# Performance work log

Measured on AMD Instinct MI355X. Metric: run time of the kernel, lower is better.

The kernel has to match this reference:

```python
"""Two layers of a hybrid autoregressive decoder trunk.

Layer i uses token mixer (i mod 2): layer 0 is a causal multi-scale pooling mixer
(PoolFormer style), layer 1 is MoBA block-sparse attention with learned top-k block
choice and a T5 relative-position bias. Every mixer is followed by a dense squared-ReLU
MLP. Every sub-layer is pre-RMSNorm, adaLN-modulated (shift, scale, gate) by a
per-sequence conditioning vector c, and added to the residual stream. A final RMSNorm
is applied at the end.

Inputs:  x (BATCH, SEQ, D_MODEL) float32, c (BATCH, D_MODEL) float32, plus parameters.
Output:  (BATCH, SEQ, D_MODEL).
"""
import math
import jax, jax.numpy as jnp
from jax import lax

D_MODEL = 1024
BATCH = 4
SEQ = 8192
DEPTH = 2

N_MIXERS = 2
N_POOL_LAYERS = (DEPTH + 1) // 2
N_MOBA_LAYERS = DEPTH // 2
POOL_WINDOWS = (2, 4, 8, 16)
N_POOL_GROUPS = len(POOL_WINDOWS)
POOL_GROUP = D_MODEL // N_POOL_GROUPS
HEAD_DIM = 64
N_HEADS = D_MODEL // HEAD_DIM
MOBA_BLOCK = 256
MOBA_TOPK = 3
Q_CHUNK = 128
NUM_BUCKETS = 32
MAX_DISTANCE = 1024
D_FF = 4 * D_MODEL
EPS = 1e-6


def rmsnorm(x, g):
    xf = x.astype(jnp.float32)
    y = xf * lax.rsqrt(jnp.mean(xf * xf, axis=-1, keepdims=True) + EPS)
    return (y * g.astype(jnp.float32)).astype(x.dtype)


def modulate(h, shift, scale):
    return h * (1 + scale[:, None, :]) + shift[:, None, :]


def t5_bucket(dist):
    """Causal (unidirectional) T5 bucket of a non-negative int32 distance."""
    max_exact = NUM_BUCKETS // 2
    nf = jnp.maximum(dist, 1).astype(jnp.float32)
    large = max_exact + (jnp.log(nf / max_exact) / math.log(MAX_DISTANCE / max_exact)
                         * (NUM_BUCKETS - max_exact)).astype(jnp.int32)
    large = jnp.minimum(large, NUM_BUCKETS - 1)
    return jnp.where(dist < max_exact, dist, large)


def pool_mixer(h, w_pool, pool_scale):
    """Causal multi-scale pooling: per channel group g, trailing mean over POOL_WINDOWS[g]
    positions (count excludes positions before the sequence start) minus the token,
    then a per-group linear map and a per-channel scale."""
    B, S, D = h.shape
    hf = h.astype(jnp.float32)
    cs = jnp.concatenate([jnp.zeros((B, 1, D), jnp.float32), jnp.cumsum(hf, axis=1)], axis=1)
    t = jnp.arange(S)
    groups = []
    for g, w in enumerate(POOL_WINDOWS):
        sl = slice(g * POOL_GROUP, (g + 1) * POOL_GROUP)
        cs_g = cs[:, :, sl]
        lo = jnp.maximum(t + 1 - w, 0)
        win_sum = cs_g[:, 1:] - jnp.take(cs_g, lo, axis=1)
        cnt = jnp.minimum(t + 1, w).astype(jnp.float32)[None, :, None]
        groups.append(win_sum / cnt - hf[:, :, sl])
    pooled = jnp.stack(groups, axis=2)
    y = jnp.einsum('bsgi,gio->bsgo', pooled, w_pool.astype(jnp.float32)).reshape(B, S, D)
    return (y * pool_scale.astype(jnp.float32)).astype(h.dtype)


def moba_attention(h, w_qkv, w_o, rel_bias):
    """MoBA: per head, each query scores every fully-past key block by q . mean(k_block),
    keeps the top min(3, #past blocks) plus its own block (causal inside), and attends
    over the gathered blocks' keys/values with a T5 relative-position bias."""
    B, S, D = h.shape
    H, Dh, BL = N_HEADS, HEAD_DIM, MOBA_BLOCK
    qkv = h @ w_qkv
    q, k, v = jnp.split(qkv, 3, axis=-1)
    q = q.reshape(B, S, H, Dh).transpose(0, 2, 1, 3)
    k = k.reshape(B, S, H, Dh).transpose(0, 2, 1, 3)
    v = v.reshape(B, S, H, Dh).transpose(0, 2, 1, 3)
    nb = -(-S // BL)
    pad = nb * BL - S
    kb = jnp.pad(k, ((0, 0), (0, 0), (0, pad), (0, 0))).reshape(B, H, nb, BL, Dh)
    vb = jnp.pad(v, ((0, 0), (0, 0), (0, pad), (0, 0))).reshape(B, H, nb, BL, Dh)
    kmean = jnp.mean(kb.astype(jnp.float32), axis=3)
    top = min(MOBA_TOPK, nb - 1)
    scale = HEAD_DIM ** -0.5
    rb = rel_bias.astype(jnp.float32)
    rbT = rb.T
    bi = jnp.arange(B)[:, None, None]
    hi = jnp.arange(H)[None, :, None]
    hi4 = jnp.arange(H)[None, :, None, None]
    n_chunks = S // Q_CHUNK

    def chunk_fn(ci):
        s0 = ci * Q_CHUNK
        qf = lax.dynamic_slice_in_dim(q, s0, Q_CHUNK, axis=2).astype(jnp.float32)
        tq = s0 + jnp.arange(Q_CHUNK)
        own = s0 // BL
        k_own = lax.dynamic_index_in_dim(kb, own, axis=2, keepdims=False)
        v_own = lax.dynamic_index_in_dim(vb, own, axis=2, keepdims=False)
        dist_own = tq[:, None] - (own * BL + jnp.arange(BL))[None, :]
        bias_own = rb[t5_bucket(jnp.maximum(dist_own, 0))].transpose(2, 0, 1)[None]
        logit_own = jnp.einsum('bhqd,bhkd->bhqk', qf, k_own.astype(jnp.float32)) * scale + bias_own
        logit_own = jnp.where((dist_own >= 0)[None, None], logit_own, -jnp.inf)
        logits = []
        sel = []
        if top > 0:
            gate = jnp.einsum('bhqd,bhnd->bhqn', qf, kmean)
            past = jnp.arange(nb) < own
            gate = jnp.where(past[None, None, None], gate, -jnp.inf)
            _, idx = lax.top_k(gate, top)
            for r in range(top):
                idx_r = idx[..., r]
                k_sel = kb[bi, hi, idx_r]
                kpos = idx_r[..., None] * BL + jnp.arange(BL)
                dist = tq[None, None, :, None] - kpos
                bias_r = rbT[hi4, t5_bucket(jnp.maximum(dist, 0))]
                lg = jnp.einsum('bhqd,bhqkd->bhqk', qf, k_sel.astype(jnp.float32)) * scale + bias_r
                lg = jnp.where((idx_r < own)[..., None], lg, -jnp.inf)
                logits.append(lg)
                sel.append(idx_r)
        logits.append(logit_own)
        p = jax.nn.softmax(jnp.concatenate(logits, axis=-1), axis=-1)
        out = jnp.einsum('bhqk,bhkd->bhqd', p[..., top * BL:], v_own.astype(jnp.float32))
        for r in range(top):
            v_sel = vb[bi, hi, sel[r]]
            out = out + jnp.einsum('bhqk,bhqkd->bhqd', p[..., r * BL:(r + 1) * BL],
                                   v_sel.astype(jnp.float32))
        return out.astype(h.dtype)

    o = lax.map(chunk_fn, jnp.arange(n_chunks))
    o = o.transpose(1, 0, 3, 2, 4).reshape(B, S, D)
    return o @ w_o


def squared_relu_mlp(h, w_up, w_down):
    a = jax.nn.relu(h @ w_up)
    return (a * a) @ w_down


def setup_inputs(seed: int = 0) -> dict:
    key = jax.random.key(seed)
    ks = jax.random.split(key, 16)
    f32 = jnp.float32
    D = D_MODEL
    nrm = lambda k, shape, s: jax.random.normal(k, shape, f32) * s
    return {
        "x": nrm(ks[0], (BATCH, SEQ, D), 1.0),
        "c": nrm(ks[1], (BATCH, D), 1.0),
        "rel_bias": nrm(ks[2], (NUM_BUCKETS, N_HEADS), 0.5),
        "w_mod": nrm(ks[3], (DEPTH, D, 6 * D), 0.5 * D ** -0.5),
        "b_mod": nrm(ks[4], (DEPTH, 6 * D), 0.02),
        "norm_mix": 1.0 + nrm(ks[5], (DEPTH, D), 0.02),
        "norm_mlp": 1.0 + nrm(ks[6], (DEPTH, D), 0.02),
        "w_pool": nrm(ks[7], (N_POOL_LAYERS, N_POOL_GROUPS, POOL_GROUP, POOL_GROUP), POOL_GROUP ** -0.5),
        "pool_scale": 1.0 + nrm(ks[8], (N_POOL_LAYERS, D), 0.05),
        "w_qkv": nrm(ks[9], (N_MOBA_LAYERS, D, 3 * D), D ** -0.5),
        "w_o": nrm(ks[10], (N_MOBA_LAYERS, D, D), D ** -0.5),
        "w_up": nrm(ks[11], (DEPTH, D, D_FF), D ** -0.5),
        "w_down": nrm(ks[12], (DEPTH, D_FF, D), D_FF ** -0.5),
        "norm_final": 1.0 + nrm(ks[13], (D,), 0.02),
    }


def reference(x, c, rel_bias, w_mod, b_mod, norm_mix, norm_mlp, w_pool, pool_scale,
              w_qkv, w_o, w_up, w_down, norm_final):
    c_act = jax.nn.silu(c)
    for i in range(DEPTH):
        mod = c_act @ w_mod[i] + b_mod[i]
        sh1, sc1, g1, sh2, sc2, g2 = jnp.split(mod, 6, axis=-1)
        h = modulate(rmsnorm(x, norm_mix[i]), sh1, sc1)
        if i % N_MIXERS == 0:
            y = pool_mixer(h, w_pool[i // N_MIXERS], pool_scale[i // N_MIXERS])
        else:
            y = moba_attention(h, w_qkv[i // N_MIXERS], w_o[i // N_MIXERS], rel_bias)
        x = x + g1[:, None, :] * y
        h = modulate(rmsnorm(x, norm_mlp[i]), sh2, sc2)
        x = x + g2[:, None, :] * squared_relu_mlp(h, w_up[i], w_down[i])
    return rmsnorm(x, norm_final)
```

## Files before the change

### kernel.hip

```cpp
#include <hip/hip_runtime.h>
#include <utility>
#include <cstdio>
#include <cstdint>

__device__ __forceinline__ float shx(float v, int m, int lane) { return __builtin_bit_cast(float, __builtin_amdgcn_ds_bpermute((lane ^ m) << 2, __builtin_bit_cast(int, v))); }
__device__ __forceinline__ unsigned shup(unsigned v, int o, int lane) { return (unsigned)__builtin_amdgcn_ds_bpermute(((lane - o) & 63) << 2, (int)v); }
__device__ __forceinline__ size_t hm_off(size_t row, int b, int h) { return (row + (size_t)(15 * b + h) * 8192) * 64; }
__device__ __forceinline__ int lane_id() { unsigned z = 0u; asm volatile("" : "+s"(z)); return (int)__builtin_amdgcn_mbcnt_hi(~0u, __builtin_amdgcn_mbcnt_lo(~0u, z)); }

namespace pg8 {
#define PG8_LAS __attribute__((address_space(3)))
#define PG8_GAS __attribute__((address_space(1)))
typedef unsigned short bf16_t;
typedef short bf16x8 __attribute__((ext_vector_type(8)));
typedef float f32x4 __attribute__((ext_vector_type(4)));
typedef unsigned u32x4 __attribute__((ext_vector_type(4)));
constexpr int BM = 256, BK = 64, HALF = 128, HTB = HALF * BK * 2, STAGE_BYTES = 8 * HTB, NXCD = 8, WGM = 8;

__host__ __device__ __forceinline__ int lds_byte(int r, int c) { const int st = (r >> 4) * 2 + (c >> 5), rr = r & 15, cc = c & 31, ob = rr * 64 + cc * 2; return st * 1024 + (ob ^ (((ob >> 9) & 1) << 5)); }
__host__ __device__ __forceinline__ void stage_rc(int b, int& R, int& C) { const int st = b / 1024, sb = b % 1024, swz = sb ^ (((sb >> 9) & 1) << 5); R = (st >> 1) * 16 + swz / 64; C = (st & 1) * 32 + (swz % 64) / 2; }
__host__ __device__ __forceinline__ int perm32(int rho) { const int n = rho >> 4, i = rho & 15; return 8 * (i >> 2) + 4 * n + (i & 3); }

struct Unit { int pm, pn; };
struct Gemm { const PG8_GAS bf16_t* A; const PG8_GAS bf16_t* Bt; int M, N, K, lda, a_pn_off, a_tileb; };
// ... 578 lines not shown
__device__ __forceinline__ void build_lut(LAS unsigned char* lds, const GAS float* rel_bias, int h, int tid) {
    for (int i = tid; i < LUTN; i += NWAVES * 64) ((LAS float*)(lds + L_LUT))[i] = (i <= 2047) ? rel_bias[t5_bucket(2047 - i) * NH + h] * LOG2E : 0.f;
}
__device__ __forceinline__ void qk_tile(f32x16& p0, f32x16& p1, lds_cptr Kt, const bf16x8* qr, const f32x16& cinit, int r32, int hi) {
    lds_cptr kb = Kt + hi * 1024 + r32 * 16;
#pragma unroll
    for (int d0 = 0; d0 < 4; ++d0) {
        const bf16x8 b0 = *(LAS const bf16x8*)(kb + d0 * 2048), b1 = *(LAS const bf16x8*)(kb + d0 * 2048 + 512);
        if (d0 == 0) { p0 = __builtin_amdgcn_mfma_f32_32x32x16_bf16(b0, qr[0], cinit, 0, 0, 0); p1 = __builtin_amdgcn_mfma_f32_32x32x16_bf16(b1, qr[0], cinit, 0, 0, 0); }
        else { p0 = __builtin_amdgcn_mfma_f32_32x32x16_bf16(b0, qr[d0], p0, 0, 0, 0); p1 = __builtin_amdgcn_mfma_f32_32x32x16_bf16(b1, qr[d0], p1, 0, 0, 0); }
    }
}
template <bool BIAS, bool MASK>
__device__ __forceinline__ void softmax_tile(f32x16& p0, f32x16& p1, LAS const float* lutp, int jt, int qrel, int hi, float& l, v4u* pa) {
#pragma unroll
    for (int r = 0; r < 16; ++r) { const int ko = 64 * jt + (r & 3) + 8 * (r >> 2);
        if (BIAS) { p0[r] += lutp[ko]; p1[r] += lutp[ko + 32]; }
        if (MASK) { const int kv = ko + 4 * hi; if (kv > qrel) p0[r] = -INFINITY; if (kv + 32 > qrel) p1[r] = -INFINITY; }
        p0[r] = __builtin_amdgcn_exp2f(p0[r]); p1[r] = __builtin_amdgcn_exp2f(p1[r]); }
    float s = 0.f;
#pragma unroll
    for (int r = 0; r < 16; ++r) s += p0[r] + p1[r];
    l += s;
    pa[0] = (v4u){cvtpk(p0[0], p0[1]), cvtpk(p0[2], p0[3]), cvtpk(p0[4], p0[5]), cvtpk(p0[6], p0[7])};
    pa[1] = (v4u){cvtpk(p0[8], p0[9]), cvtpk(p0[10], p0[11]), cvtpk(p0[12], p0[13]), cvtpk(p0[14], p0[15])};
    pa[2] = (v4u){cvtpk(p1[0], p1[1]), cvtpk(p1[2], p1[3]), cvtpk(p1[4], p1[5]), cvtpk(p1[6], p1[7])};
    pa[3] = (v4u){cvtpk(p1[8], p1[9]), cvtpk(p1[10], p1[11]), cvtpk(p1[12], p1[13]), cvtpk(p1[14], p1[15])};
}
__device__ __forceinline__ void pv_tile(f32x16* o, lds_cptr vp, const v4u* pa) {
#pragma unroll
    for (int d0 = 0; d0 < 2; ++d0)
#pragma unroll
        for (int ks = 0; ks < 4; ++ks) { const s16x4 lo = vtr(vp + d0 * 4096 + ks * 1024), hi = vtr(vp + d0 * 4096 + ks * 1024 + 512);
            const bf16x8 vf = (bf16x8){lo[0], lo[1], lo[2], lo[3], hi[0], hi[1], hi[2], hi[3]};
            o[d0] = __builtin_amdgcn_mfma_f32_32x32x16_bf16(vf, __builtin_bit_cast(bf16x8, pa[ks]), o[d0], 0, 0, 0); }
}
__device__ __forceinline__ void qk_half(f32x16& p, lds_cptr Kt, int s, const bf16x8* qr, const f32x16& cinit, int r32, int hi) {
    lds_cptr kb = Kt + hi * 1024 + r32 * 16 + s * 512;
#pragma unroll
    for (int d0 = 0; d0 < 4; ++d0) { const bf16x8 b0 = *(LAS const bf16x8*)(kb + d0 * 2048);
        if (d0 == 0) p = __builtin_amdgcn_mfma_f32_32x32x16_bf16(b0, qr[0], cinit, 0, 0, 0); else p = __builtin_amdgcn_mfma_f32_32x32x16_bf16(b0, qr[d0], p, 0, 0, 0); }
}
template <bool BIAS>
__device__ __forceinline__ void softmax_half(f32x16& p, LAS const float* lutp, int jt, int s, float& l, v4u& pa0, v4u& pa1) {
#pragma unroll
    for (int r = 0; r < 16; ++r) { const int ko = 64 * jt + 32 * s + (r & 3) + 8 * (r >> 2);
        if (BIAS) p[r] += lutp[ko];
        p[r] = __builtin_amdgcn_exp2f(p[r]); }
    float sm = 0.f;
#pragma unroll
    for (int r = 0; r < 16; ++r) sm += p[r];
    l += sm;
    pa0 = (v4u){cvtpk(p[0], p[1]), cvtpk(p[2], p[3]), cvtpk(p[4], p[5]), cvtpk(p[6], p[7])};
    pa1 = (v4u){cvtpk(p[8], p[9]), cvtpk(p[10], p[11]), cvtpk(p[12], p[13]), cvtpk(p[14], p[15])};
}
__device__ __forceinline__ void pv_half(f32x16* o, lds_cptr vp, int s, const v4u& pa0, const v4u& pa1) {
#pragma unroll
    for (int d0 = 0; d0 < 2; ++d0)
#pragma unroll
        for (int kk = 0; kk < 2; ++kk) { const int ks = 2 * s + kk; const s16x4 lo = vtr(vp + d0 * 4096 + ks * 1024), hi = vtr(vp + d0 * 4096 + ks * 1024 + 512);
            const bf16x8 vf = (bf16x8){lo[0], lo[1], lo[2], lo[3], hi[0], hi[1], hi[2], hi[3]};
            o[d0] = __builtin_amdgcn_mfma_f32_32x32x16_bf16(vf, __builtin_bit_cast(bf16x8, kk ? pa1 : pa0), o[d0], 0, 0, 0); }
}
struct SlotD { int kind, t, idx; };
__device__ __forceinline__ constexpr SlotD slot_desc(int g) {
    if (g < 4) return SlotD{0, 0, g};
    if (g < 8) return SlotD{0, 1, g - 4};
    if (g < 56) { const int tt = (g - 8) / 8 + 1, i = (g - 8) % 8; return (i & 1) ? SlotD{1, tt - 1, i >> 1} : SlotD{0, tt + 1, i >> 1}; }
    if (g < 60) return SlotD{1, 6, g - 56};
    return SlotD{1, 7, g - 60};
}
template <bool BIAS>
struct TileMath {
    f32x16 P[2]; unsigned pk[2][8]; v4u fr[3]; f32x2_t lv[4]; float e0, e1, l0, l1;
    f32x16* o; lds_cptr kb, vp0; const bf16x8* qr; const f32x16* cinit; LAS const float* lutp;
    template <int G> __device__ __forceinline__ v4u load_frag() { constexpr SlotD d = slot_desc(G);
        if (d.kind == 0) return *(LAS const v4u*)(kb + (d.t >> 1) * 8192 + (d.t & 1) * 512 + d.idx * 2048);
        constexpr int d0 = d.idx >> 1, ks = 2 * (d.t & 1) + (d.idx & 1); lds_cptr vp = vp0 + (d.t >> 1) * 8192 + d0 * 4096 + ks * 1024;
        const s16x4 a = vtr(vp), c = vtr(vp + 512); return __builtin_bit_cast(v4u, (bf16x8){a[0], a[1], a[2], a[3], c[0], c[1], c[2], c[3]}); }
    template <int Q> __device__ __forceinline__ f32x2_t lut_pair() { constexpr int t = Q >> 3, r0 = 2 * (Q & 7), ko = 64 * (t >> 1) + 32 * (t & 1) + (r0 & 3) + 8 * (r0 >> 2); return (f32x2_t){lutp[ko], lutp[ko + 1]}; }
    template <int Q> __device__ __forceinline__ void chunk() { constexpr int t = Q >> 3, c = Q & 7;
        if constexpr (Q > 0) { l0 += e0; l1 += e1; pk[((Q - 1) >> 3) & 1][(Q - 1) & 7] = cvtpk(e0, e1); }
        float x0 = P[t & 1][2 * c], x1 = P[t & 1][2 * c + 1];
        if constexpr (BIAS) { x0 += lv[Q & 3][0]; x1 += lv[Q & 3][1]; if constexpr (Q + 3 < 64) lv[(Q + 3) & 3] = lut_pair<Q + 3>(); }
        e0 = __builtin_amdgcn_exp2f(x0); e1 = __builtin_amdgcn_exp2f(x1); }
    template <int G> __device__ __forceinline__ void slot() {
        if constexpr (G + 2 < 64) fr[(G + 2) % 3] = load_frag<G + 2>();
        { constexpr SlotD d = slot_desc(G); const bf16x8 a = __builtin_bit_cast(bf16x8, fr[G % 3]);
          if constexpr (d.kind == 0) { if constexpr (d.idx == 0) P[d.t & 1] = __builtin_amdgcn_mfma_f32_32x32x16_bf16(a, qr[0], *cinit, 0, 0, 0); else P[d.t & 1] = __builtin_amdgcn_mfma_f32_32x32x16_bf16(a, qr[d.idx], P[d.t & 1], 0, 0, 0); }
          else { constexpr int d0 = d.idx >> 1, kk = d.idx & 1;
              o[d0] = __builtin_amdgcn_mfma_f32_32x32x16_bf16(a, __builtin_bit_cast(bf16x8, (v4u){pk[d.t & 1][4 * kk], pk[d.t & 1][4 * kk + 1], pk[d.t & 1][4 * kk + 2], pk[d.t & 1][4 * kk + 3]}), o[d0], 0, 0, 0); } }
        if constexpr (G >= 4 && G < 8) { chunk<2 * (G - 4)>(); chunk<2 * (G - 4) + 1>(); }
        else if constexpr (G >= 8 && G < 56) chunk<G>();
        else if constexpr (G >= 56 && G < 60) { chunk<56 + 2 * (G - 56)>(); chunk<56 + 2 * (G - 56) + 1>(); if constexpr (G == 59) { l0 += e0; l1 += e1; pk[1][7] = cvtpk(e0, e1); } }
        __builtin_amdgcn_sched_barrier(0);
    }
    template <int... G> __device__ __forceinline__ void run(std::integer_sequence<int, G...>) { (slot<G>(), ...); }
};
template <bool BIAS>
__device__ __forceinline__ void tile_math(f32x16* o, float& l, lds_cptr Kl, lds_cptr vp0, const bf16x8* qr, const f32x16& cinit, LAS const float* lutp, int r32, int hi) {
    TileMath<BIAS> T; T.o = o; T.kb = Kl + hi * 1024 + r32 * 16; T.vp0 = vp0; T.qr = qr; T.cinit = &cinit; T.lutp = lutp; T.e0 = T.e1 = T.l0 = T.l1 = 0.f;
    if constexpr (BIAS) { T.lv[0] = T.template lut_pair<0>(); T.lv[1] = T.template lut_pair<1>(); T.lv[2] = T.template lut_pair<2>(); }
    T.fr[0] = T.template load_frag<0>(); T.fr[1] = T.template load_frag<1>();
    __builtin_amdgcn_sched_barrier(0);
    T.run(std::make_integer_sequence<int, 64>{});
    l += T.l0 + T.l1;
}
__device__ __forceinline__ void load_q_raw(bf16x8* qr, const GAS bf16* Qb, size_t qrow, int b, int h, int hi) {
#pragma unroll
    for (int d0 = 0; d0 < 4; ++d0) { const v4u v = *(const GAS v4u*)(Qb + hm_off(qrow, b, h) + d0 * 16 + hi * 8); qr[d0] = __builtin_bit_cast(bf16x8, v); }
}
__device__ __forceinline__ float q_norm2(const bf16x8* qr) {
    float q2 = 0.f;
#pragma unroll
    for (int d0 = 0; d0 < 4; ++d0) { const v4u v = __builtin_bit_cast(v4u, qr[d0]);
#pragma unroll
        for (int j = 0; j < 4; ++j) { const float a = __builtin_bit_cast(float, v[j] << 16), c = __builtin_bit_cast(float, v[j] & 0xffff0000u); q2 += a * a + c * c; } }
    return swap_add(q2);
}

__device__ __forceinline__ float ref_exponent(float q2, float kmax2, float bmax) { return __builtin_sqrtf(q2 * kmax2) * 1.002f + bmax + 0.01f; }
__device__ __forceinline__ void head_bounds(const GAS float* KBM, const GAS float* rel_bias, int bh, int h, int lane, float& kmax2, float& bmax) {
    float k = KBM[bh * 32 + (lane & 31)], bb = rel_bias[(lane & 31) * NH + h] * LOG2E;
#pragma unroll
    for (int o = 1; o < 32; o <<= 1) { k = fmaxf(k, shx(k, o, lane)); bb = fmaxf(bb, shx(bb, o, lane)); }
    kmax2 = k; bmax = bb;
}
__device__ __forceinline__ void store_row(GAS bf16* rowp, const f32x16* o, float scale, int hi, bool act) {
    unsigned w0[8], w1[8];
#pragma unroll
    for (int k = 0; k < 4; ++k) { w0[2 * k] = cvtpk(o[0][4 * k] * scale, o[0][4 * k + 1] * scale); w0[2 * k + 1] = cvtpk(o[0][4 * k + 2] * scale, o[0][4 * k + 3] * scale);
        w1[2 * k] = cvtpk(o[1][4 * k] * scale, o[1][4 * k + 1] * scale); w1[2 * k + 1] = cvtpk(o[1][4 * k + 2] * scale, o[1][4 * k + 3] * scale); }
#pragma unroll
    for (int i = 0; i < 8; ++i) { auto r = __builtin_amdgcn_permlane32_swap(w0[i], w1[i], false, false); w0[i] = r[0]; w1[i] = r[1]; }
    if (act) {
#pragma unroll
        for (int k = 0; k < 4; ++k) *(GAS v4u*)(rowp + 32 * hi + 8 * k) = (v4u){w0[2 * k], w0[2 * k + 1], w1[2 * k], w1[2 * k + 1]}; }
}
__device__ __forceinline__ void add_row(f32x16* o, const GAS bf16* rowp, int hi) {
    v4u v[4];
#pragma unroll
    for (int k = 0; k < 4; ++k) v[k] = *(const GAS v4u*)(rowp + 32 * hi + 8 * k);
#pragma unroll
    for (int k = 0; k < 4; ++k) { auto r0 = __builtin_amdgcn_permlane32_swap(v[k][0], v[k][2], false, false); auto r1 = __builtin_amdgcn_permlane32_swap(v[k][1], v[k][3], false, false);
        o[0][4 * k] += __builtin_bit_cast(float, r0[0] << 16); o[0][4 * k + 1] += __builtin_bit_cast(float, r0[0] & 0xffff0000u);
        o[0][4 * k + 2] += __builtin_bit_cast(float, r1[0] << 16); o[0][4 * k + 3] += __builtin_bit_cast(float, r1[0] & 0xffff0000u);
        o[1][4 * k] += __builtin_bit_cast(float, r0[1] << 16); o[1][4 * k + 1] += __builtin_bit_cast(float, r0[1] & 0xffff0000u);
        o[1][4 * k + 2] += __builtin_bit_cast(float, r1[1] << 16); o[1][4 * k + 3] += __builtin_bit_cast(float, r1[1] & 0xffff0000u); }
}
__device__ __forceinline__ GAS bf16* po_row(GAS unsigned char* ws, GAS float* outbuf, int b, int h, int t, int slot) {
    return (b < 2 ? (GAS bf16*)outbuf : (GAS bf16*)(ws + WS_POB)) + ((((size_t)((b & 1) * 16 + h) * SEQ + t) * 3 + slot) * 64);
}

__device__ __forceinline__ void route(Frame& F) {
    GAS unsigned char* ws = F.ws;
    const GAS bf16* Qb = (const GAS bf16*)(ws + WS_Q); const GAS bf16* Kb = (const GAS bf16*)(ws + WS_K);
    const GAS float* KMP = (const GAS float*)(ws + WS_KMP);
    GAS unsigned short* SEG = (GAS unsigned short*)(ws + WS_SEG); GAS unsigned* CNT = (GAS unsigned*)(ws + WS_CNT); GAS unsigned* TOT = (GAS unsigned*)(ws + WS_CTL) + CW_TOT;
    GAS float* KBM = (GAS float*)(ws + WS_KBM);
    int tid = F.wave * 64 + lane_id(); asm volatile("" : "+v"(tid));
    const int hf = tid >> 8, t = tid & 255, lane = tid & 63, w4 = (tid >> 6) & 3;
    LAS float* kms = (LAS float*)(F.lds + hf * 16384);
    LAS unsigned* cntw = (LAS unsigned*)(F.lds + hf * 16384 + 8192);
    LAS float* kbw = (LAS float*)(F.lds + hf * 16384 + 8192 + 512);
    for (int it = 0; it < 4; ++it) {
        const int id = it * 512 + F.vcu * 2 + hf, own = id >> 6, bh = id & 63, b = bh >> 4, h = bh & 15;
        __syncthreads();
        for (int i = t; i < NBLK * 64; i += 256) { const int n = i >> 6, d = i & 63; const size_t o = ((size_t)(b * 32 + n) * 2) * 1024 + h * 64 + d; kms[i] = (KMP[o] + KMP[o + 1024]) * (1.0f / 256.0f); }
        const size_t row = (size_t)b * SEQ + own * BLK + t;
        float q[64];
        { const GAS v4u* qp = (const GAS v4u*)(Qb + hm_off(row, b, h));
#pragma unroll
          for (int i = 0; i < 8; ++i) { const v4u v = qp[i];
#pragma unroll
              for (int j = 0; j < 4; ++j) { q[8 * i + 2 * j] = __builtin_bit_cast(float, v[j] << 16); q[8 * i + 2 * j + 1] = __builtin_bit_cast(float, v[j] & 0xffff0000u); } } }
        { const GAS v4u* kp = (const GAS v4u*)(Kb + hm_off(row, b, h)); float k2 = 0.f;
#pragma unroll
          for (int i = 0; i < 8; ++i) { const v4u v = kp[i];
#pragma unroll
              for (int j = 0; j < 4; ++j) { const float a = __builtin_bit_cast(float, v[j] << 16), c = __builtin_bit_cast(float, v[j] & 0xffff0000u); k2 += a * a + c * c; } }
#pragma unroll
          for (int o = 1; o < 64; o <<= 1) k2 = fmaxf(k2, shx(k2, o, lane));
          if (lane == 0) kbw[w4] = k2; }
        __syncthreads();
        float g1 = -INFINITY, g2 = -INFINITY, g3 = -INFINITY; int i1 = -1, i2 = -1, i3 = -1;
        for (int n = 0; n < own; ++n) {
            float g = 0.f;
#pragma unroll
            for (int d4 = 0; d4 < 16; ++d4) { const f32x4 kv = *(const LAS f32x4*)(kms + n * 64 + 4 * d4); g += q[4 * d4] * kv[0] + q[4 * d4 + 1] * kv[1] + q[4 * d4 + 2] * kv[2] + q[4 * d4 + 3] * kv[3]; }
            if (g > g1) { g3 = g2; i3 = i2; g2 = g1; i2 = i1; g1 = g; i1 = n; }
            else if (g > g2) { g3 = g2; i3 = i2; g2 = g; i2 = n; }
            else if (g > g3) { g3 = g; i3 = n; }
        }
        for (int n = 0; n < own; ++n) { const unsigned long long mm = __ballot(i1 == n || i2 == n || i3 == n); if (lane == 0) cntw[w4 * 32 + n] = (unsigned)__popcll(mm); }
        __syncthreads();
        for (int n = 0; n < own; ++n) { const bool has = (i1 == n || i2 == n || i3 == n); const unsigned long long mm = __ballot(has);
            if (has) { unsigned base = 0; for (int w = 0; w < w4; ++w) base += cntw[w * 32 + n];
                const unsigned rank = (unsigned)__popcll(mm & ((1ull << lane) - 1ull)); const unsigned slot = (i1 == n) ? 0u : (i2 == n) ? 1u : 2u;
                SEG[(((size_t)bh * 32 + own) * 32 + n) * 256 + base + rank] = (unsigned short)(t | (slot << 8)); } }
        if (t < own) { const unsigned c = cntw[t] + cntw[32 + t] + cntw[64 + t] + cntw[96 + t]; CNT[((size_t)bh * 32 + own) * 32 + t] = c; (void)__hip_atomic_fetch_add(TOT + bh * 31 + t, c, RLX_AGENT); }
        if (t == 0) KBM[bh * 32 + own] = fmaxf(fmaxf(kbw[0], kbw[1]), fmaxf(kbw[2], kbw[3]));
    }
    __syncthreads();
}

struct GTile { unsigned info; bf16x8 qr[4]; };
struct GRun { int e, c0, c1; };
__device__ __forceinline__ void dma_kv(LAS unsigned char* kv, const GAS bf16* Kb, const GAS bf16* Vb, int b, int h, int n, int w, int lane) {
#pragma unroll
    for (int t = 0; t < 4; ++t) {
        const size_t kr = (size_t)b * SEQ + n * BLK + 64 * t + lane, vr = (size_t)b * SEQ + n * BLK + 64 * t + 16 * (w & 3) + (lane >> 2);
        __builtin_amdgcn_global_load_lds((const GAS unsigned*)(Kb + hm_off(kr, b, h) + w * 8), (LAS unsigned*)(kv + L_K + t * 8192 + w * 1024), 16, 0, 0);
        __builtin_amdgcn_global_load_lds((const GAS unsigned*)(Vb + hm_off(vr, b, h) + (w >> 2) * 32 + (lane & 3) * 8), (LAS unsigned*)(kv + L_V + t * 8192 + w * 1024), 16, 0, 0);
    }
}
__device__ __forceinline__ void gather(Frame& F) {
    GAS unsigned char* ws = F.ws;
    const GAS bf16* Qb = (const GAS bf16*)(ws + WS_Q); const GAS bf16* Kb = (const GAS bf16*)(ws + WS_K); const GAS bf16* Vb = (const GAS bf16*)(ws + WS_V);
    const GAS unsigned short* SEG = (const GAS unsigned short*)(ws + WS_SEG); const GAS unsigned* CNT = (const GAS unsigned*)(ws + WS_CNT); const GAS unsigned* TOT = (const GAS unsigned*)(ws + WS_CTL) + CW_TOT;
    const GAS float* KBM = (const GAS float*)(ws + WS_KBM); GAS float* PL = (GAS float*)(ws + WS_PL);
    int tid = F.wave * 64 + lane_id(); asm volatile("" : "+v"(tid));
    const int lane = tid & 63, w = __builtin_amdgcn_readfirstlane(tid >> 6), r32 = lane & 31, hi = lane >> 5;
    LAS unsigned* pre = (LAS unsigned*)(F.lds + L_PRE);
    __syncthreads();
    if (w == 0) { unsigned loc = 0;
        for (int i = 0; i < 31; ++i) { const unsigned nc = (TOT[31 * lane + i] + 255u) >> 8; loc += nc + (nc ? 1u : 0u); }
        unsigned inc = loc;
#pragma unroll
        for (int o = 1; o < 64; o <<= 1) { const unsigned v = shup(inc, o, lane); if (lane >= o) inc += v; }
        unsigned run = inc - loc;
        for (int i = 0; i < 31; ++i) { pre[31 * lane + i] = run; const unsigned nc = (TOT[31 * lane + i] + 255u) >> 8; run += nc + (nc ? 1u : 0u); }
        if (lane == 63) pre[1984] = run; }
    __syncthreads();
    const int U = (int)pre[1984];
    int p = (int)(((long)F.vcu * U) / F.G); const int phi = (int)(((long)(F.vcu + 1) * U) / F.G);
    int e = 0; { int lo = 0, hi2 = 1984; while (hi2 - lo > 1) { const int mid = (lo + hi2) >> 1; if ((int)pre[mid] <= p) lo = mid; else hi2 = mid; } e = lo; }
    auto next_run = [&](GRun& R) -> bool {
        while (p < phi) {
            while (p >= (int)pre[e + 1]) ++e;
            const int k = p - (int)pre[e], nch = (int)pre[e + 1] - (int)pre[e] - 1;
            const int c0 = k > 0 ? k - 1 : 0; int c1 = phi - (int)pre[e] - 1; c1 = c1 < nch ? c1 : nch;
            p = (int)pre[e] + 1 + c1;
            if (c1 > c0) { R.e = e; R.c0 = c0; R.c1 = c1; return true; }
        }
        return false;
    };
    auto scan_cnt = [&](unsigned v) -> unsigned { unsigned inc = v;
#pragma unroll
        for (int o = 1; o < 32; o <<= 1) { const unsigned t2 = shup(inc, o, lane); if ((lane & 31) >= o) inc += t2; }
        return inc; };
    int cur_h = -1, cur_bh = -1, rb = 0; float kmax2 = 0.f, bmax = 0.f, rb31 = 0.f;
    GRun cur, nxt; bool hc = next_run(cur);
    unsigned cntN = 0, totN = 0, cumv = 0, tot = 0;
    if (hc) { const int bh = cur.e / 31, n = cur.e - bh * 31; dma_kv(F.lds, Kb, Vb, bh >> 4, bh & 15, n, w, lane);
        cntN = ((lane & 31) > n) ? CNT[((size_t)bh * 32 + (lane & 31)) * 32 + n] : 0u; totN = TOT[cur.e]; }
    GTile tcur, tnxt; unsigned ownB = 0, entB = 0xffffffffu; bool mine = false;
    auto fetch_ent = [&](int c, bool valid, int n, const GAS unsigned short* segb, unsigned cv, unsigned tt, unsigned& own_o) -> unsigned {
        const unsigned g0 = 256u * c + 32u * w, g = g0 + r32;
        const bool tile_ok = valid && g0 < tt;
        unsigned own = (unsigned)(n + 1), base = 0u;
        if (tile_ok) {
            int lo = n + 1, hi2 = 32;
            while (hi2 - lo > 1) { const int mid = (lo + hi2) >> 1; if (__builtin_amdgcn_readlane(cv, mid - 1) <= g0) lo = mid; else hi2 = mid; }
            own = (unsigned)lo; base = (lo == n + 1) ? 0u : __builtin_amdgcn_readlane(cv, lo - 1);
            for (int o = lo + 1; o < 32; ++o) { const unsigned s2 = __builtin_amdgcn_readlane(cv, o - 1); if (s2 > g0 + 31u) break; if (s2 <= g) { own = (unsigned)o; base = s2; } }
        }
        const bool lane_ok = tile_ok && g < tt;
        const unsigned idx = lane_ok ? (g - base) : 0u;
        const unsigned v = (unsigned)segb[(size_t)own * 32 * 256 + idx];
        own_o = own;
        return lane_ok ? v : 0xffffffffu;
    };
    auto make_tile = [&](unsigned ent, unsigned own, int b, int h, int n, GTile& T) {
        const bool act = ent != 0xffffffffu;
        const int tq = act ? (int)(own * BLK + (ent & 255u)) : SEQ - 1;
        T.info = (unsigned)tq | (act ? (((ent >> 8) & 3u) << 16) | (1u << 18) | ((own - n <= 4) ? (1u << 19) : 0u) : 0u);
        load_q_raw(T.qr, Qb, (size_t)b * SEQ + tq, b, h, hi);
    };
    auto start_run = [&](const GRun& R) {
        const int bh = R.e / 31, n = R.e - bh * 31; const GAS unsigned short* segb = SEG + ((size_t)bh * 32 * 32 + n) * 256;
        cumv = scan_cnt(cntN); tot = totN;
        mine = (unsigned)(256 * R.c0 + 32 * w) < tot;
        entB = 0xffffffffu; ownB = 0;
        if (mine) { unsigned ownA; const unsigned entA = fetch_ent(R.c0, true, n, segb, cumv, tot, ownA); make_tile(entA, ownA, bh >> 4, bh & 15, n, tcur);
            entB = fetch_ent(R.c0 + 1, R.c0 + 1 < R.c1, n, segb, cumv, tot, ownB); }
    };
    if (hc) start_run(cur);
    while (hc) {
        const bool hn = next_run(nxt);
        const int c0 = cur.c0, c1 = cur.c1, bh = cur.e / 31, n = cur.e - bh * 31, b = bh >> 4, h = bh & 15;
        const GAS unsigned short* segb = SEG + ((size_t)bh * 32 * 32 + n) * 256;
        LAS unsigned char* kv = F.lds + rb * 65536;
        __builtin_amdgcn_s_waitcnt(0x0F70);
        __syncthreads();
        if (hn) { const int bh2 = nxt.e / 31, n2 = nxt.e - bh2 * 31;
            cntN = ((lane & 31) > n2) ? CNT[((size_t)bh2 * 32 + (lane & 31)) * 32 + n2] : 0u; totN = TOT[nxt.e]; }
        if (bh != cur_bh) { head_bounds(KBM, F.rel_bias, bh, h, lane, kmax2, bmax); rb31 = F.rel_bias[31 * NH + h] * LOG2E; cur_bh = bh;
            if (h != cur_h) { build_lut(F.lds, F.rel_bias, h, tid); cur_h = h; __syncthreads(); } }
        const lds_cptr Kl = (lds_cptr)(kv + L_K), vp0 = (lds_cptr)(kv + L_V) + ((lane >> 4) & 1) * 32 + (lane & 3) * 8 + (4 * hi + ((lane & 15) >> 2)) * 64;
        if (mine) for (int c = c0; c < c1; ++c) {
            if ((unsigned)(256 * c + 32 * w) >= tot) break;
            make_tile(entB, ownB, b, h, n, tnxt);
            entB = fetch_ent(c + 2, c + 2 < c1, n, segb, cumv, tot, ownB);
            const unsigned info = tcur.info; const int tq = (int)(info & 0xffffu); const bool near = (info >> 19) & 1u;
            const float mref = ref_exponent(q_norm2(tcur.qr), kmax2, bmax);
            const bool anynear = __any(near);
            const int tqrel = near ? (tq - n * BLK) : 1755;
            LAS const float* lutp = (LAS const float*)(F.lds + L_LUT) + (2047 - tqrel + 4 * hi);
            f32x16 cinit; { const float cc = anynear ? -mref : (rb31 - mref);
#pragma unroll
                for (int r = 0; r < 16; ++r) cinit[r] = cc; }
            f32x16 o[2]; o[0] = f32x16{}; o[1] = f32x16{}; float l = 0.f;
            if (anynear) tile_math<true>(o, l, Kl, vp0, tcur.qr, cinit, lutp, r32, hi); else tile_math<false>(o, l, Kl, vp0, tcur.qr, cinit, lutp, r32, hi);
            l = swap_add(l);
            { const bool act = (info >> 18) & 1u; const int slot = (int)((info >> 16) & 3u);
              GAS bf16* dump = (GAS bf16*)(ws + WS_DUMP) + (size_t)F.vcu * 4096 + lane * 64;
              store_row(act ? po_row(ws, F.out, b, h, tq, slot) : dump - 32 * hi, o, 1.0f, hi, true);
              GAS float* plp = act ? PL + (((size_t)bh * SEQ + tq) * 3) + slot : (GAS float*)dump;
              *plp = l; }
            tcur = tnxt;
        }
        if (hn) { start_run(nxt);
            const int bh2 = nxt.e / 31, n2 = nxt.e - bh2 * 31; dma_kv(F.lds + (rb ^ 1) * 65536, Kb, Vb, bh2 >> 4, bh2 & 15, n2, w, lane); }
        cur = nxt; hc = hn; rb ^= 1;
    }
    asm volatile("s_waitcnt vmcnt(0)" ::: "memory");
    __syncthreads();
}

__device__ __forceinline__ void own_block(Frame& F) {
    GAS unsigned char* ws = F.ws;
    const GAS bf16* Qb = (const GAS bf16*)(ws + WS_Q); const GAS bf16* Kb = (const GAS bf16*)(ws + WS_K); const GAS bf16* Vb = (const GAS bf16*)(ws + WS_V); GAS bf16* Ob = (GAS bf16*)(ws + WS_O);
    const GAS float* KBM = (const GAS float*)(ws + WS_KBM); const GAS float* PL = (const GAS float*)(ws + WS_PL);
    int tid = F.wave * 64 + lane_id(); asm volatile("" : "+v"(tid));
    const int lane = tid & 63, w = __builtin_amdgcn_readfirstlane(tid >> 6), r32 = lane & 31, hi = lane >> 5;
    const int bh = F.vcu & 63, b = bh >> 4, h = bh & 15, own0 = F.vcu >> 6, nun = (NBLK - own0 + 3) / 4;
    __syncthreads();
    build_lut(F.lds, F.rel_bias, h, tid);
    float kmax2, bmax; head_bounds(KBM, F.rel_bias, bh, h, lane, kmax2, bmax);
    const int qrel = 32 * w + r32;
    LAS const float* lutp = (LAS const float*)(F.lds + L_LUT) + (2047 - qrel + 4 * hi);
    const int jd = w >> 1;
    bf16x8 qn[4];
    dma_kv(F.lds, Kb, Vb, b, h, own0, w, lane);
    load_q_raw(qn, Qb, (size_t)b * SEQ + own0 * BLK + qrel, b, h, hi);
    for (int i = 0; i < nun; ++i) {
        const int own = own0 + 4 * i; const size_t qrow = (size_t)b * SEQ + own * BLK + qrel;
        LAS unsigned char* kv = F.lds + (i & 1) * 65536;
        bf16x8 qr[4];
#pragma unroll
        for (int d0 = 0; d0 < 4; ++d0) qr[d0] = qn[d0];
        asm volatile("s_waitcnt vmcnt(0)" ::: "memory");
        __syncthreads();
        if (i + 1 < nun) { dma_kv(F.lds + ((i + 1) & 1) * 65536, Kb, Vb, b, h, own + 4, w, lane); load_q_raw(qn, Qb, qrow + 4 * BLK, b, h, hi); }
        const float mref = ref_exponent(q_norm2(qr), kmax2, bmax);
// ... 115 lines not shown
```

Before: 1.814 ms.

## Compute MoBA routing gate scores with MFMA and prefetch next query block

Rewrites the MoBA block-routing stage so each query-to-block-mean gate score is computed with bf16 MFMA. Block means are split into hi/lo bf16 parts to keep precision. The top-3 selection becomes a branchless per-lane insert followed by a cross-half merge via permlane32_swap. Q/K rows and block means for the next iteration are prefetched into registers and LDS is double-buffered, so one barrier per iteration is removed. It also balances work by pairing query blocks (own, 31-own, ...). Risks are small numeric differences from the hi/lo bf16 split, possible tie-order differences in top-k, and higher register pressure.

After: 1.778 ms. -2.0%, faster.

```diff
diff --git a/kernel.hip b/kernel.hip
--- a/kernel.hip
+++ b/kernel.hip
@@ -754,6 +754,24 @@
     return (b < 2 ? (GAS bf16*)outbuf : (GAS bf16*)(ws + WS_POB)) + ((((size_t)((b & 1) * 16 + h) * SEQ + t) * 3 + slot) * 64);
 }
 
+__device__ __forceinline__ void glds16(const GAS void* gsrc, unsigned lds_dst) {
+    unsigned keep;
+    asm volatile("s_mov_b32 %0, m0\n\ts_mov_b32 m0, %2\n\ts_nop 0\n\tglobal_load_lds_dwordx4 %1, off\n\ts_mov_b32 m0, %0" : "=&s"(keep) : "v"(gsrc), "s"(lds_dst) : "memory");
+}
+struct Top3 { float g1, g2, g3; int i1, i2, i3; };
+__device__ __forceinline__ void top3_insert(Top3& T, float g, int n) {
+    const bool c1 = g > T.g1, c2 = g > T.g2, c3 = g > T.g3;
+    T.g3 = c2 ? T.g2 : (c3 ? g : T.g3); T.i3 = c2 ? T.i2 : (c3 ? n : T.i3);
+    T.g2 = c1 ? T.g1 : (c2 ? g : T.g2); T.i2 = c1 ? T.i1 : (c2 ? n : T.i2);
+    T.g1 = c1 ? g : T.g1;               T.i1 = c1 ? n : T.i1;
+}
+__device__ __forceinline__ void top3_insert_tie(Top3& T, float g, int n) {
+    const bool ok = n >= 0;
+    const bool c1 = ok && (g > T.g1 || (g == T.g1 && n < T.i1) || T.i1 < 0), c2 = ok && (g > T.g2 || (g == T.g2 && n < T.i2) || T.i2 < 0), c3 = ok && (g > T.g3 || (g == T.g3 && n < T.i3) || T.i3 < 0);
+    T.g3 = c2 ? T.g2 : (c3 ? g : T.g3); T.i3 = c2 ? T.i2 : (c3 ? n : T.i3);
+    T.g2 = c1 ? T.g1 : (c2 ? g : T.g2); T.i2 = c1 ? T.i1 : (c2 ? n : T.i2);
+    T.g1 = c1 ? g : T.g1;               T.i1 = c1 ? n : T.i1;
+}
 __device__ __forceinline__ void route(Frame& F) {
     GAS unsigned char* ws = F.ws;
     const GAS bf16* Qb = (const GAS bf16*)(ws + WS_Q); const GAS bf16* Kb = (const GAS bf16*)(ws + WS_K);
@@ -761,48 +779,88 @@
     GAS unsigned short* SEG = (GAS unsigned short*)(ws + WS_SEG); GAS unsigned* CNT = (GAS unsigned*)(ws + WS_CNT); GAS unsigned* TOT = (GAS unsigned*)(ws + WS_CTL) + CW_TOT;
     GAS float* KBM = (GAS float*)(ws + WS_KBM);
     int tid = F.wave * 64 + lane_id(); asm volatile("" : "+v"(tid));
-    const int hf = tid >> 8, t = tid & 255, lane = tid & 63, w4 = (tid >> 6) & 3;
-    LAS float* kms = (LAS float*)(F.lds + hf * 16384);
-    LAS unsigned* cntw = (LAS unsigned*)(F.lds + hf * 16384 + 8192);
-    LAS float* kbw = (LAS float*)(F.lds + hf * 16384 + 8192 + 512);
+    const int hf = tid >> 8, t = tid & 255, lane = tid & 63, w4 = __builtin_amdgcn_readfirstlane((tid >> 6) & 3), r32 = lane & 31, hi = lane >> 5;
+    constexpr int HS = 20480;
+    LAS unsigned char* hb = F.lds + __builtin_amdgcn_readfirstlane(hf) * HS;
+    LAS unsigned* cntw = (LAS unsigned*)(hb + 16384);
+    LAS float* kbw = (LAS float*)(hb + 16384 + 512);
+    const int ua = (F.vcu * 2 + hf) >> 6, bh = (F.vcu * 2 + hf) & 63, b = bh >> 4, h = bh & 15;
+    auto own_of = [&](int it) -> int { return it == 0 ? ua : it == 1 ? 31 - ua : it == 2 ? 8 + ua : 23 - ua; };
+    v4u kreg[8]; float kmreg[8]; bf16x8 qf[2][4];
+    auto prefetch = [&](int own) {
+        const size_t row0 = (size_t)b * SEQ + own * BLK + 64 * w4;
+#pragma unroll
+        for (int tq = 0; tq < 2; ++tq)
+#pragma unroll
+            for (int d0 = 0; d0 < 4; ++d0) qf[tq][d0] = __builtin_bit_cast(bf16x8, *(const GAS v4u*)(Qb + hm_off(row0 + 32 * tq + r32, b, h) + d0 * 16 + hi * 8));
+#pragma unroll
+        for (int i = 0; i < 8; ++i) kreg[i] = *(const GAS v4u*)(Kb + hm_off(row0 + 8 * i, b, h) + lane * 8);
+#pragma unroll
+        for (int j = 0; j < 8; ++j) { const int i = t + 256 * j, n = i >> 6, d = i & 63; const size_t o = ((size_t)(b * 32 + n) * 2) * 1024 + h * 64 + d; kmreg[j] = (KMP[o] + KMP[o + 1024]) * (1.0f / 256.0f); }
+    };
+    prefetch(own_of(0));
+    const unsigned fro = (unsigned)(r32 * 128), swz = (unsigned)((r32 >> 1) & 7);
+#pragma unroll 1
     for (int it = 0; it < 4; ++it) {
-        const int id = it * 512 + F.vcu * 2 + hf, own = id >> 6, bh = id & 63, b = bh >> 4, h = bh & 15;
+        const int own = own_of(it);
+        LAS unsigned char* kmh = hb + (it & 1) * 8192; LAS unsigned char* kml = kmh + 4096;
+#pragma unroll
+        for (int j = 0; j < 8; ++j) { const int i = t + 256 * j, n = i >> 6, d = i & 63; const float x = kmreg[j];
+            const unsigned xb = __builtin_bit_cast(unsigned, x), hb16 = (xb + 0x7fffu + ((xb >> 16) & 1u)) >> 16; const float xh = __builtin_bit_cast(float, hb16 << 16), xl = x - xh;
+            const unsigned lb = __builtin_bit_cast(unsigned, xl), lb16 = (lb + 0x7fffu + ((lb >> 16) & 1u)) >> 16;
+            const int pos = n * 128 + (((d >> 3) ^ ((n >> 1) & 7)) * 16) + (d & 7) * 2;
+            *(LAS unsigned short*)(kmh + pos) = (unsigned short)hb16; *(LAS unsigned short*)(kml + pos) = (unsigned short)lb16; }
+        { float k2 = 0.f;
+#pragma unroll
+          for (int i = 0; i < 8; ++i) { float r2 = 0.f;
+#pragma unroll
+              for (int j = 0; j < 4; ++j) { const float a = __builtin_bit_cast(float, kreg[i][j] << 16), c = __builtin_bit_cast(float, kreg[i][j] & 0xffff0000u); r2 += a * a + c * c; }
+              r2 += shx(r2, 1, lane); r2 += shx(r2, 2, lane); r2 += shx(r2, 4, lane); k2 = fmaxf(k2, r2); }
+          k2 = fmaxf(k2, shx(k2, 8, lane)); k2 = fmaxf(k2, shx(k2, 16, lane)); k2 = fmaxf(k2, shx(k2, 32, lane));
+          if (lane == 0) kbw[(it & 1) * 4 + w4] = k2; }
+        bf16x8 qc[2][4];
+#pragma unroll
+        for (int tq = 0; tq < 2; ++tq)
+#pragma unroll
+            for (int d0 = 0; d0 < 4; ++d0) qc[tq][d0] = qf[tq][d0];
         __syncthreads();
-        for (int i = t; i < NBLK * 64; i += 256) { const int n = i >> 6, d = i & 63; const size_t o = ((size_t)(b * 32 + n) * 2) * 1024 + h * 64 + d; kms[i] = (KMP[o] + KMP[o + 1024]) * (1.0f / 256.0f); }
-        const size_t row = (size_t)b * SEQ + own * BLK + t;
-        float q[64];
-        { const GAS v4u* qp = (const GAS v4u*)(Qb + hm_off(row, b, h));
-#pragma unroll
-          for (int i = 0; i < 8; ++i) { const v4u v = qp[i];
-#pragma unroll
-              for (int j = 0; j < 4; ++j) { q[8 * i + 2 * j] = __builtin_bit_cast(float, v[j] << 16); q[8 * i + 2 * j + 1] = __builtin_bit_cast(float, v[j] & 0xffff0000u); } } }
-        { const GAS v4u* kp = (const GAS v4u*)(Kb + hm_off(row, b, h)); float k2 = 0.f;
-#pragma unroll
-          for (int i = 0; i < 8; ++i) { const v4u v = kp[i];
-#pragma unroll
-              for (int j = 0; j < 4; ++j) { const float a = __builtin_bit_cast(float, v[j] << 16), c = __builtin_bit_cast(float, v[j] & 0xffff0000u); k2 += a * a + c * c; } }
-#pragma unroll
-          for (int o = 1; o < 64; o <<= 1) k2 = fmaxf(k2, shx(k2, o, lane));
-          if (lane == 0) kbw[w4] = k2; }
+        if (it < 3) prefetch(own_of(it + 1));
+        f32x16 acc[2]; acc[0] = f32x16{}; acc[1] = f32x16{};
+#pragma unroll
+        for (int d0 = 0; d0 < 4; ++d0) { const unsigned co = ((unsigned)(2 * d0 + hi) ^ swz) * 16;
+            const bf16x8 ah = *(const LAS bf16x8*)(kmh + fro + co), al = *(const LAS bf16x8*)(kml + fro + co);
+#pragma unroll
+            for (int tq = 0; tq < 2; ++tq) { acc[tq] = __builtin_amdgcn_mfma_f32_32x32x16_bf16(ah, qc[tq][d0], acc[tq], 0, 0, 0); acc[tq] = __builtin_amdgcn_mfma_f32_32x32x16_bf16(al, qc[tq][d0], acc[tq], 0, 0, 0); } }
+        Top3 R;
+#pragma unroll
+        for (int tq = 0; tq < 2; ++tq) { Top3 T{-INFINITY, -INFINITY, -INFINITY, -1, -1, -1};
+#pragma unroll
+            for (int r = 0; r < 16; ++r) { const int n = crow(r, hi); const float g = acc[tq][r]; top3_insert(T, n < own ? g : -INFINITY, n < own ? n : -1); }
+            Top3 P; { auto x1 = __builtin_amdgcn_permlane32_swap(__float_as_uint(T.g1), __float_as_uint(T.g1), false, false); P.g1 = __uint_as_float(hi ? x1[0] : x1[1]);
+                      auto x2 = __builtin_amdgcn_permlane32_swap(__float_as_uint(T.g2), __float_as_uint(T.g2), false, false); P.g2 = __uint_as_float(hi ? x2[0] : x2[1]);
+                      auto x3 = __builtin_amdgcn_permlane32_swap(__float_as_uint(T.g3), __float_as_uint(T.g3), false, false); P.g3 = __uint_as_float(hi ? x3[0] : x3[1]);
+                      auto y1 = __builtin_amdgcn_permlane32_swap((unsigned)T.i1, (unsigned)T.i1, false, false); P.i1 = (int)(hi ? y1[0] : y1[1]);
+                      auto y2 = __builtin_amdgcn_permlane32_swap((unsigned)T.i2, (unsigned)T.i2, false, false); P.i2 = (int)(hi ? y2[0] : y2[1]);
+                      auto y3 = __builtin_amdgcn_permlane32_swap((unsigned)T.i3, (unsigned)T.i3, false, false); P.i3 = (int)(hi ? y3[0] : y3[1]); }
+            top3_insert_tie(T, P.g1, P.i1); top3_insert_tie(T, P.g2, P.i2); top3_insert_tie(T, P.g3, P.i3);
+            if (tq == hi) R = T; }
+        const int i1 = R.i1, i2 = R.i2, i3 = R.i3;
+        unsigned rk1 = 0, rk2 = 0, rk3 = 0;
+        for (int n = 0; n < own; ++n) { const bool h1 = i1 == n, h2 = i2 == n, h3 = i3 == n; const unsigned long long mm = __ballot(h1 || h2 || h3);
+            const unsigned rank = __builtin_amdgcn_mbcnt_hi((unsigned)(mm >> 32), __builtin_amdgcn_mbcnt_lo((unsigned)mm, 0u));
+            rk1 = h1 ? rank : rk1; rk2 = h2 ? rank : rk2; rk3 = h3 ? rank : rk3;
+            if (lane == 0) cntw[w4 * 32 + n] = (unsigned)__popcll(mm); }
         __syncthreads();
-        float g1 = -INFINITY, g2 = -INFINITY, g3 = -INFINITY; int i1 = -1, i2 = -1, i3 = -1;
-        for (int n = 0; n < own; ++n) {
-            float g = 0.f;
-#pragma unroll
-            for (int d4 = 0; d4 < 16; ++d4) { const f32x4 kv = *(const LAS f32x4*)(kms + n * 64 + 4 * d4); g += q[4 * d4] * kv[0] + q[4 * d4 + 1] * kv[1] + q[4 * d4 + 2] * kv[2] + q[4 * d4 + 3] * kv[3]; }
-            if (g > g1) { g3 = g2; i3 = i2; g2 = g1; i2 = i1; g1 = g; i1 = n; }
-            else if (g > g2) { g3 = g2; i3 = i2; g2 = g; i2 = n; }
-            else if (g > g3) { g3 = g; i3 = n; }
-        }
-        for (int n = 0; n < own; ++n) { const unsigned long long mm = __ballot(i1 == n || i2 == n || i3 == n); if (lane == 0) cntw[w4 * 32 + n] = (unsigned)__popcll(mm); }
-        __syncthreads();
-        for (int n = 0; n < own; ++n) { const bool has = (i1 == n || i2 == n || i3 == n); const unsigned long long mm = __ballot(has);
-            if (has) { unsigned base = 0; for (int w = 0; w < w4; ++w) base += cntw[w * 32 + n];
-                const unsigned rank = (unsigned)__popcll(mm & ((1ull << lane) - 1ull)); const unsigned slot = (i1 == n) ? 0u : (i2 == n) ? 1u : 2u;
-                SEG[(((size_t)bh * 32 + own) * 32 + n) * 256 + base + rank] = (unsigned short)(t | (slot << 8)); } }
+#pragma unroll
+        for (int sl = 0; sl < 3; ++sl) { const int n = sl == 0 ? i1 : sl == 1 ? i2 : i3; const unsigned rk = sl == 0 ? rk1 : sl == 1 ? rk2 : rk3;
+            const int nn = n & 31; unsigned base = 0;
+#pragma unroll
+            for (int w = 0; w < 3; ++w) { const unsigned v = cntw[w * 32 + nn]; base += (w < w4) ? v : 0u; }
+            if (n >= 0) SEG[(((size_t)bh * 32 + own) * 32 + n) * 256 + base + rk] = (unsigned short)(t | (sl << 8)); }
         if (t < own) { const unsigned c = cntw[t] + cntw[32 + t] + cntw[64 + t] + cntw[96 + t]; CNT[((size_t)bh * 32 + own) * 32 + t] = c; (void)__hip_atomic_fetch_add(TOT + bh * 31 + t, c, RLX_AGENT); }
-        if (t == 0) KBM[bh * 32 + own] = fmaxf(fmaxf(kbw[0], kbw[1]), fmaxf(kbw[2], kbw[3]));
-    }
+        if (t == 0) KBM[bh * 32 + own] = fmaxf(fmaxf(kbw[(it & 1) * 4], kbw[(it & 1) * 4 + 1]), fmaxf(kbw[(it & 1) * 4 + 2], kbw[(it & 1) * 4 + 3]));
+    }
+    asm volatile("s_waitcnt vmcnt(0)" ::: "memory");
     __syncthreads();
 }
 
```
